# Optimization experiments

Hardware: AMD Instinct MI355X
Metric: run time of the kernel (lower is better)

Reference implementation:

```python
import math
import jax, jax.numpy as jnp
from jax import lax
import numpy as np

D_MODEL = 1024
BATCH = 8
SEQ = 2048
DEPTH = 1

PLE_DIM = 256
Q_BLOCK = 128

NSA_HEADS = 8
NSA_GROUPS = 2
NSA_HPG = NSA_HEADS // NSA_GROUPS
HEAD_DIM = 64
CMP_BLOCK = 32
CMP_STRIDE = 16
CMP_HIDDEN = 256
SEL_BLOCK = 64
SEL_TOPK = 8
WINDOW = 512
SEL_FORCE = 1.0e4

DIFF_HEADS = 4
DIFF_DH = 64
DIFF_VDIM = 2 * DIFF_DH

PEER_HEADS = 8
PEER_NKEYS = 128
PEER_NEXPERTS = PEER_NKEYS * PEER_NKEYS
PEER_DKEY = 256
PEER_TOPK = 16
PEER_CHUNK = 128

NSA_WIDTH = NSA_HEADS * HEAD_DIM
NSA_KV = NSA_GROUPS * HEAD_DIM
DIFF_QK = DIFF_HEADS * DIFF_DH
DIFF_WIDTH = DIFF_HEADS * DIFF_VDIM
IN_SPLITS = (NSA_WIDTH, 6 * NSA_KV, 3 * NSA_HEADS, 2 * DIFF_QK, 2 * DIFF_QK, DIFF_WIDTH, D_MODEL, D_MODEL)
IN_COLS = NSA_WIDTH + 6 * NSA_KV + 3 * NSA_HEADS + 4 * DIFF_QK + DIFF_WIDTH + 2 * D_MODEL

DEEPNORM_ALPHA = (2.0 * DEPTH) ** 0.25
DEEPNORM_BETA = (8.0 * DEPTH) ** -0.25
NEG = -1.0e30


def alibi_slopes(n):
    return jnp.exp2(-8.0 * jnp.arange(1, n + 1, dtype=jnp.float32) / n)


def layer_norm(x, g, b, eps=1e-5):
    xf = x.astype(jnp.float32)
    mu = jnp.mean(xf, axis=-1, keepdims=True)
    var = jnp.mean(jnp.square(xf - mu), axis=-1, keepdims=True)
    return ((xf - mu) * lax.rsqrt(var + eps) * g.astype(jnp.float32) + b.astype(jnp.float32)).astype(x.dtype)


def masked_softmax(s, mask):
    s = jnp.where(mask, s, NEG)
    m = jnp.max(s, axis=-1, keepdims=True)
    e = jnp.where(mask, jnp.exp(s - m), 0.0)
    return e / jnp.maximum(jnp.sum(e, axis=-1, keepdims=True), 1e-30)


def compress_kv(kv, pos_emb, w1, w2):
    S = kv.shape[2]
    nc = (S - CMP_BLOCK) // CMP_STRIDE + 1
    idx = jnp.arange(nc)[:, None] * CMP_STRIDE + jnp.arange(CMP_BLOCK)[None, :]
    blocks = kv[:, :, idx] + pos_emb
    flat = blocks.reshape(blocks.shape[:3] + (CMP_BLOCK * HEAD_DIM,))
    return jax.nn.gelu(flat @ w1, approximate=False) @ w2


def cmp_to_sel_weights(nc, n_sel):
    c0 = jnp.arange(nc)[:, None] * CMP_STRIDE
    s0 = jnp.arange(n_sel)[None, :] * SEL_BLOCK
    ov = jnp.minimum(c0 + CMP_BLOCK, s0 + SEL_BLOCK) - jnp.maximum(c0, s0)
    return jnp.clip(ov, 0, None).astype(jnp.float32) / CMP_BLOCK


def token_mixers(h, w_in, cmp_pos_k, cmp_pos_v, cmp_k_w1, cmp_k_w2, cmp_v_w1, cmp_v_w2,
                 lam_q1, lam_k1, lam_q2, lam_k2, diff_norm_g, w_branch_nsa, w_branch_diff, w_out, layer_idx):
    B, S, _ = h.shape
    dt = h.dtype
    f32 = jnp.float32
    nq = S // Q_BLOCK
    proj = h @ w_in
    cuts = np.cumsum(IN_SPLITS)[:-1].tolist()
    q_n, kv_n, g_n, q_d, k_d, v_d, gate_a, gate_b = jnp.split(proj, cuts, axis=-1)

    q_n = q_n.reshape(B, S, NSA_GROUPS, NSA_HPG, HEAD_DIM).transpose(0, 2, 3, 1, 4) * (HEAD_DIM ** -0.5)
    kv_n = kv_n.reshape(B, S, 6, NSA_GROUPS, HEAD_DIM).transpose(2, 0, 3, 1, 4)
    k_c, v_c, k_s, v_s, k_w, v_w = [kv_n[j] for j in range(6)]
    kc = compress_kv(k_c, cmp_pos_k, cmp_k_w1, cmp_k_w2)
    vc = compress_kv(v_c, cmp_pos_v, cmp_v_w1, cmp_v_w2)
    nc = kc.shape[2]
    c_end = jnp.arange(nc) * CMP_STRIDE + (CMP_BLOCK - 1)
    n_sel = S // SEL_BLOCK
    k_sel = min(SEL_TOPK, n_sel)
    sel_w = cmp_to_sel_weights(nc, n_sel)
    ks_blk = k_s.reshape(B, NSA_GROUPS, n_sel, SEL_BLOCK, HEAD_DIM)
    vs_blk = v_s.reshape(B, NSA_GROUPS, n_sel, SEL_BLOCK, HEAD_DIM)
    kw_pad = jnp.pad(k_w, ((0, 0), (0, 0), (WINDOW, 0), (0, 0)))
    vw_pad = jnp.pad(v_w, ((0, 0), (0, 0), (WINDOW, 0), (0, 0)))
    gates_n = jax.nn.sigmoid(g_n.reshape(B, nq, Q_BLOCK, NSA_GROUPS, NSA_HPG, 3)).transpose(1, 0, 3, 4, 2, 5)
    slopes_n = alibi_slopes(NSA_HEADS).reshape(NSA_GROUPS, NSA_HPG)[None, :, :, None, None]
    q_n_blk = jnp.moveaxis(q_n.reshape(B, NSA_GROUPS, NSA_HPG, nq, Q_BLOCK, HEAD_DIM), 3, 0)
    bi = jnp.arange(B)[:, None, None, None]
    gi = jnp.arange(NSA_GROUPS)[None, :, None, None]

    q_d = q_d.reshape(B, S, 2, DIFF_HEADS, DIFF_DH) * (DIFF_DH ** -0.5)
    k_d = k_d.reshape(B, S, 2, DIFF_HEADS, DIFF_DH)
    q1_blk = jnp.moveaxis(q_d[:, :, 0].transpose(0, 2, 1, 3).reshape(B, DIFF_HEADS, nq, Q_BLOCK, DIFF_DH), 2, 0)
    q2_blk = jnp.moveaxis(q_d[:, :, 1].transpose(0, 2, 1, 3).reshape(B, DIFF_HEADS, nq, Q_BLOCK, DIFF_DH), 2, 0)
    k1 = k_d[:, :, 0].transpose(0, 2, 1, 3)
    k2 = k_d[:, :, 1].transpose(0, 2, 1, 3)
    v_d = v_d.reshape(B, S, DIFF_HEADS, DIFF_VDIM).transpose(0, 2, 1, 3)
    lam_init = 0.8 - 0.6 * math.exp(-0.3 * layer_idx)
    lam = (jnp.exp(jnp.sum(lam_q1.astype(f32) * lam_k1.astype(f32)))
           - jnp.exp(jnp.sum(lam_q2.astype(f32) * lam_k2.astype(f32))) + lam_init)
    slopes_d = alibi_slopes(DIFF_HEADS)[None, :, None, None]
    key_pos = jnp.arange(S)
    norm_g = diff_norm_g.astype(f32)

    def block(args):
        i, qn, gn, qa, qb = args
        t = i * Q_BLOCK + jnp.arange(Q_BLOCK)
        dist_c = (t[:, None] - c_end[None, :]).astype(f32)
        s = jnp.einsum('bghqd,bgcd->bghqc', qn, kc).astype(f32) - slopes_n * dist_c
        p_cmp = masked_softmax(s, dist_c >= 0)
        o_cmp = jnp.einsum('bghqc,bgcd->bghqd', p_cmp.astype(dt), vc)
        imp = jnp.einsum('bghqc,cj->bgqj', p_cmp, sel_w)
        jb = jnp.arange(n_sel)[None, :]
        cur = (t // SEL_BLOCK)[:, None]
        allowed = jb * SEL_BLOCK <= t[:, None]
        forced = (jb == 0) | (jb == cur) | (jb == cur - 1)
        score = jnp.where(forced, SEL_FORCE, jnp.where(allowed, imp, -SEL_FORCE))
        _, sel = lax.top_k(score, k_sel)
        L = k_sel * SEL_BLOCK
        ks = ks_blk[bi, gi, sel].reshape(B, NSA_GROUPS, Q_BLOCK, L, HEAD_DIM)
        vs = vs_blk[bi, gi, sel].reshape(B, NSA_GROUPS, Q_BLOCK, L, HEAD_DIM)
        pos = (sel[..., None] * SEL_BLOCK + jnp.arange(SEL_BLOCK)).reshape(B, NSA_GROUPS, Q_BLOCK, L)
        dist_s = (t[None, None, :, None] - pos).astype(f32)[:, :, None]
        s = jnp.einsum('bghqd,bgqld->bghql', qn, ks).astype(f32) - slopes_n * dist_s
        o_slc = jnp.einsum('bghql,bgqld->bghqd', masked_softmax(s, dist_s >= 0).astype(dt), vs)
        kw = lax.dynamic_slice_in_dim(kw_pad, i * Q_BLOCK, WINDOW + Q_BLOCK, axis=2)
        vw = lax.dynamic_slice_in_dim(vw_pad, i * Q_BLOCK, WINDOW + Q_BLOCK, axis=2)
        wpos = i * Q_BLOCK - WINDOW + jnp.arange(WINDOW + Q_BLOCK)
        dist_w = t[:, None] - wpos[None, :]
        mask_w = (dist_w >= 0) & (dist_w < WINDOW) & (wpos[None, :] >= 0)
        s = jnp.einsum('bghqd,bgld->bghql', qn, kw).astype(f32) - slopes_n * dist_w.astype(f32)
        o_win = jnp.einsum('bghql,bgld->bghqd', masked_softmax(s, mask_w).astype(dt), vw)
        o_nsa = gn[..., 0:1] * o_cmp + gn[..., 1:2] * o_slc + gn[..., 2:3] * o_win
        o_nsa = o_nsa.transpose(0, 3, 1, 2, 4).reshape(B, Q_BLOCK, NSA_WIDTH)
        dist_d = (t[:, None] - key_pos[None, :]).astype(f32)
        mask_d = dist_d >= 0
        bias = -slopes_d * dist_d
        a1 = masked_softmax(jnp.einsum('bhqd,bhkd->bhqk', qa, k1).astype(f32) + bias, mask_d)
        a2 = masked_softmax(jnp.einsum('bhqd,bhkd->bhqk', qb, k2).astype(f32) + bias, mask_d)
        o = jnp.einsum('bhqk,bhkv->bhqv', (a1 - lam * a2).astype(dt), v_d).astype(f32)
        o = o * lax.rsqrt(jnp.mean(o * o, axis=-1, keepdims=True) + 1e-5) * norm_g * (1.0 - lam_init)
        o_diff = o.astype(dt).transpose(0, 2, 1, 3).reshape(B, Q_BLOCK, DIFF_WIDTH)
        return o_nsa, o_diff

    o_nsa, o_diff = lax.map(block, (jnp.arange(nq), q_n_blk, gates_n, q1_blk, q2_blk))
    o_nsa = jnp.moveaxis(o_nsa, 0, 1).reshape(B, S, NSA_WIDTH)
    o_diff = jnp.moveaxis(o_diff, 0, 1).reshape(B, S, DIFF_WIDTH)
    merged = (jax.nn.sigmoid(gate_a) * (o_nsa @ w_branch_nsa)
              + jax.nn.sigmoid(gate_b) * (o_diff @ w_branch_diff))
    return merged @ w_out


def peer_ffn(h, wq, subkeys1, subkeys2, u_tab, v_tab):
    B, S, D = h.shape
    f32 = jnp.float32
    q = (h @ wq).reshape(B, S, PEER_HEADS, 2, PEER_DKEY // 2)
    s1 = jnp.einsum('bshc,kc->bshk', q[:, :, :, 0], subkeys1).astype(f32)
    s2 = jnp.einsum('bshc,kc->bshk', q[:, :, :, 1], subkeys2).astype(f32)
    v1, i1 = lax.top_k(s1, PEER_TOPK)
    v2, i2 = lax.top_k(s2, PEER_TOPK)
    cand = (v1[..., :, None] + v2[..., None, :]).reshape(B, S, PEER_HEADS, PEER_TOPK * PEER_TOPK)
    cid = (i1[..., :, None] * PEER_NKEYS + i2[..., None, :]).reshape(B, S, PEER_HEADS, PEER_TOPK * PEER_TOPK)
    sc, pick = lax.top_k(cand, PEER_TOPK)
    eid = jnp.take_along_axis(cid, pick, axis=-1)
    g = jax.nn.softmax(sc, axis=-1).astype(h.dtype)
    n_chunk = (B * S) // PEER_CHUNK
    xs = h.reshape(n_chunk, PEER_CHUNK, D)
    es = eid.reshape(n_chunk, PEER_CHUNK, PEER_HEADS, PEER_TOPK)
    gs = g.reshape(n_chunk, PEER_CHUNK, PEER_HEADS, PEER_TOPK)

    def chunk(args):
        xc, ec, gc = args
        u = u_tab[ec]
        v = v_tab[ec]
        a = jax.nn.gelu(jnp.einsum('cd,chkd->chk', xc, u), approximate=False)
        return jnp.einsum('chk,chkd->cd', gc * a, v)

    return lax.map(chunk, (xs, es, gs)).reshape(B, S, D)


def setup_inputs(seed: int = 0) -> dict:
    key = jax.random.key(seed)
    ks = jax.random.split(key, 32)
    f32 = jnp.float32
    L = DEPTH

# ... rest of the reference not shown
```

## Files before the change

### kernel.hip

```cpp
#include <hip/hip_runtime.h>
#include <hip/hip_cooperative_groups.h>
#include <cstdio>
#include <cstring>
namespace cg = cooperative_groups;

#ifndef PHASE_MASK
#define PHASE_MASK 0x7ff
#endif
#ifndef REPEAT_MASK
#define REPEAT_MASK 0
#endif
#ifndef PROBE_SEL
#define PROBE_SEL 3
#endif
#ifndef EXTRA_SYNCS
#define EXTRA_SYNCS 0
#endif
#ifndef MULTI_LAUNCH
#define MULTI_LAUNCH 0
#endif

#define DI __device__ __forceinline__
typedef short bf16x8 __attribute__((ext_vector_type(8)));
typedef short s16x4 __attribute__((ext_vector_type(4)));
typedef float f32x16 __attribute__((ext_vector_type(16)));
typedef float f32x4 __attribute__((ext_vector_type(4)));
typedef float f32x2 __attribute__((ext_vector_type(2)));
typedef unsigned u32x4 __attribute__((ext_vector_type(4)));
typedef unsigned u32x2 __attribute__((ext_vector_type(2)));
typedef __bf16 bf2_t __attribute__((ext_vector_type(2)));
typedef unsigned short bf16_t;

#define MFMA(a, b, c) __builtin_amdgcn_mfma_f32_32x32x16_bf16((a), (b), (c), 0, 0, 0)

constexpr int T = 16384, SEQ = 2048, DM = 1024;
constexpr int NTHR = 512;
constexpr int PJ = 2176;
constexpr int NPHASE = 11;
constexpr size_t MiB = 1u << 20;
constexpr size_t WS_WINR = 0, WS_WGATE = 6 * MiB, WS_WBN = 10 * MiB, WS_WBD = 11 * MiB, WS_WOUT = 12 * MiB, WS_WQ = 14 * MiB,
                 WS_WPG = 18 * MiB, WS_WPP = 20 * MiB, WS_CW1K = 21 * MiB, WS_CW1V = 22 * MiB, WS_SMALL = 23 * MiB,
                 WS_XB = 24 * MiB, WS_R = 56 * MiB;
constexpr size_t SM_CW2K = WS_SMALL, SM_CW2V = WS_SMALL + 32768, SM_SK1 = WS_SMALL + 65536, SM_SK2 = WS_SMALL + 98304,
                 SM_CBIAS = WS_SMALL + 131072  , SM_LAM = SM_CBIAS + 32768, SM_BAR = SM_LAM + 1024;
constexpr size_t R_PROJ = WS_R, R_VT = WS_R + 68 * MiB, R_HID = WS_R + 92 * MiB, R_KC = WS_R + 94 * MiB, R_VCT = R_KC + 262144,
                 R_ONSA = WS_R + 95 * MiB, R_ODIFF = WS_R + 111 * MiB;
constexpr size_t R_MERGED = WS_R, R_UB = WS_R + 32 * MiB, R_VB = WS_R + 64 * MiB, R_EID = WS_R + 96 * MiB, R_GW = WS_R + 104 * MiB;
constexpr size_t R_UB8 = WS_R + 32 * MiB, R_VB8 = WS_R + 48 * MiB, R_USC = WS_R + 64 * MiB, R_VSC = R_USC + 65536;
constexpr size_t WS_H1 = 184 * MiB;
constexpr int LDS_BYTES = 147456;
constexpr float LN_ALPHA = 1.189207115f;
constexpr float NEGBIG = -1.0e30f;
constexpr float MINIT = -1.0e9f;

struct TJob { const float* src; bf16_t* dst; int ld, col0, ncols, npad, K, tile0; };
constexpr int MAXJOBS = 24;
struct Params {
  const float* in[28];
  float* out;
  unsigned char* ws;
  TJob jobs[MAXJOBS];
  int njobs, ntiles_t, ph_lo, ph_hi;
};

DI unsigned pack2(float a, float b) { f32x2 v = {a, b}; return __builtin_bit_cast(unsigned, __builtin_convertvector(v, bf2_t)); }
DI bf16_t f2bf(float a) { return (bf16_t)(pack2(a, 0.f) & 0xffffu); }
DI float sigmoidf_(float x) { return 1.f / (1.f + __expf(-x)); }
DI float geluf_(float x) { return 0.5f * x * (1.f + erff(x * 0.70710678118f)); }
DI float bflo(unsigned w) { return __uint_as_float(w << 16); }
DI float bfhi(unsigned w) { return __uint_as_float(w & 0xffff0000u); }
DI int crow_(int i, int h) { return (i & 3) + 8 * (i >> 2) + 4 * h; }
DI u32x4 cvt8(f32x4 a, f32x4 b) { u32x4 r; r[0] = pack2(a[0], a[1]); r[1] = pack2(a[2], a[3]); r[2] = pack2(b[0], b[1]); r[3] = pack2(b[2], b[3]); return r; }
DI f32x16 zero16() { f32x16 z; for (int i = 0; i < 16; ++i) z[i] = 0.f; return z; }

template <int TM, int TN, bool DEEP = true, class AL, class BL>
DI void gemm_kloop(f32x16 (&acc)[TM][TN], const int nk, AL aload, BL bload, unsigned char* smem) {
  constexpr int BM = 128 * TM, BN = 64 * TN;
  constexpr int STAGE = (BM + BN) * 144;
  const int tid = threadIdx.x, lane = tid & 63, w = tid >> 6, wr = w >> 1, wc = w & 1, l32 = lane & 31, h = lane >> 5;
  u32x4 ra0[2 * TM], rb0[TN], ra1[2 * TM], rb1[TN];
#define GLOAD(RA, RB, KT) { _Pragma("unroll") for (int i = 0; i < 2 * TM; ++i) { int c = tid + i * NTHR; RA[i] = aload(c >> 3, (c & 7) * 8, (KT)); } \
                            _Pragma("unroll") for (int i = 0; i < TN; ++i) { int c = tid + i * NTHR; RB[i] = bload(c >> 3, (c & 7) * 8, (KT)); } }
#define LSTORE(RA, RB, ST) { unsigned char* dA_ = smem + (ST) * STAGE; \
                            _Pragma("unroll") for (int i = 0; i < 2 * TM; ++i) { int c = tid + i * NTHR; *(u32x4*)(dA_ + (c >> 3) * 144 + (c & 7) * 16) = RA[i]; } \
                            _Pragma("unroll") for (int i = 0; i < TN; ++i) { int c = tid + i * NTHR; *(u32x4*)(dA_ + BM * 144 + (c >> 3) * 144 + (c & 7) * 16) = RB[i]; } }
#define COMPUTE(ST) { const unsigned char* sA = smem + (ST) * STAGE; const unsigned char* sB = sA + BM * 144; \
    _Pragma("unroll") for (int ks = 0; ks < 4; ++ks) { bf16x8 a[TM], b[TN]; \
      _Pragma("unroll") for (int tm = 0; tm < TM; ++tm) a[tm] = *(const bf16x8*)(sA + (wr * TM * 32 + tm * 32 + l32) * 144 + (ks * 2 + h) * 16); \
      _Pragma("unroll") for (int tn = 0; tn < TN; ++tn) b[tn] = *(const bf16x8*)(sB + (wc * TN * 32 + tn * 32 + l32) * 144 + (ks * 2 + h) * 16); \
      _Pragma("unroll") for (int tm = 0; tm < TM; ++tm) _Pragma("unroll") for (int tn = 0; tn < TN; ++tn) acc[tm][tn] = MFMA(a[tm], b[tn], acc[tm][tn]); } }
  if (!DEEP) {
    GLOAD(ra0, rb0, 0);
    __syncthreads();
    LSTORE(ra0, rb0, 0);
    __syncthreads();
    for (int kt = 0; kt < nk; ++kt) {
      const int cur = kt & 1;
      if (kt + 1 < nk) GLOAD(ra0, rb0, kt + 1);
      COMPUTE(cur);
      if (kt + 1 < nk) LSTORE(ra0, rb0, cur ^ 1);
      __syncthreads();
    }
    return;
  }
  GLOAD(ra0, rb0, 0);
  if (nk > 1) GLOAD(ra1, rb1, 1);
  __syncthreads();
  LSTORE(ra0, rb0, 0);
  __syncthreads();
  for (int kt = 0; kt < nk; kt += 2) {
    if (kt + 2 < nk) GLOAD(ra0, rb0, kt + 2);
    COMPUTE(0);
    if (kt + 1 < nk) LSTORE(ra1, rb1, 1);
    __syncthreads();
    if (kt + 1 >= nk) break;
    if (kt + 3 < nk) GLOAD(ra1, rb1, kt + 3);
    COMPUTE(1);
    if (kt + 2 < nk) LSTORE(ra0, rb0, 0);
    __syncthreads();
  }
#undef GLOAD
#undef LSTORE
#undef COMPUTE
}
template <int TM, int TN, class F>
DI void gemm_epi(f32x16 (&acc)[TM][TN], F f) {
  const int tid = threadIdx.x, lane = tid & 63, w = tid >> 6, wr = w >> 1, wc = w & 1, l32 = lane & 31, h = lane >> 5;
#pragma unroll
  for (int tm = 0; tm < TM; ++tm)
#pragma unroll
    for (int tn = 0; tn < TN; ++tn)
#pragma unroll
      for (int g = 0; g < 4; ++g)
        f(wr * TM * 32 + tm * 32 + 8 * g + 4 * h, wc * TN * 32 + tn * 32 + l32, acc[tm][tn][4 * g], acc[tm][tn][4 * g + 1], acc[tm][tn][4 * g + 2], acc[tm][tn][4 * g + 3]);
}
template <int TM, int TN, class F>
DI void gemm_epi_rows(f32x16 (&acc)[TM][TN], unsigned char* smem, F f) {
  const int tid = threadIdx.x, lane = tid & 63, w = tid >> 6, wr = w >> 1, wc = w & 1, l32 = lane & 31, h = lane >> 5;
  constexpr int RS = TN * 32 + 4;
  float* st = (float*)smem + w * (32 * RS);
#pragma unroll
  for (int tm = 0; tm < TM; ++tm) {
#pragma unroll
    for (int tn = 0; tn < TN; ++tn)
#pragma unroll
      for (int i = 0; i < 16; ++i) st[crow_(i, h) * RS + tn * 32 + l32] = acc[tm][tn][i];
    __builtin_amdgcn_s_waitcnt(0xc07f);
    constexpr int C4 = TN * 8;
#pragma unroll
    for (int i = 0; i < (32 * C4) / 64; ++i) {
      const int idx = i * 64 + lane, row = idx / C4, c4 = idx % C4;
      const f32x4 v = *(const f32x4*)(st + row * RS + c4 * 4);
      f(wr * TM * 32 + tm * 32 + row, wc * TN * 32 + c4 * 4, v);
    }
    __builtin_amdgcn_s_waitcnt(0xc07f);
  }
}
template <int TM, int TN, class F>
DI void gemm_epi_cols(f32x16 (&acc)[TM][TN], unsigned char* smem, F f) {
  const int tid = threadIdx.x, lane = tid & 63, w = tid >> 6, wr = w >> 1, wc = w & 1, l32 = lane & 31, h = lane >> 5;
  constexpr int RS = TN * 32 + 4;
  float* st = (float*)smem + w * (32 * RS);
#pragma unroll
  for (int tm = 0; tm < TM; ++tm) {
#pragma unroll
    for (int tn = 0; tn < TN; ++tn)
#pragma unroll
      for (int i = 0; i < 16; ++i) st[crow_(i, h) * RS + tn * 32 + l32] = acc[tm][tn][i];
    __builtin_amdgcn_s_waitcnt(0xc07f);
#pragma unroll
    for (int i = 0; i < TN * 2; ++i) {
      const int idx = i * 64 + lane, col = idx % (TN * 32), rg = idx / (TN * 32);
      float v[8];
#pragma unroll
      for (int r = 0; r < 8; ++r) v[r] = st[(rg * 8 + r) * RS + col];
      f(wr * TM * 32 + tm * 32 + rg * 8, wc * TN * 32 + col, v);
    }
    __builtin_amdgcn_s_waitcnt(0xc07f);
  }
}
template <int TM, int TN>
DI void zero_acc(f32x16 (&acc)[TM][TN]) {
#pragma unroll
  for (int a = 0; a < TM; ++a)
#pragma unroll
    for (int b = 0; b < TN; ++b) acc[a][b] = zero16();
}
DI u32x4 ldg16(const bf16_t* p) { return *(const u32x4*)p; }

DI void phase_prep(const Params& P, unsigned char* smem) {
  const int tid = threadIdx.x;
  float* tl = (float*)smem;
  for (int tile = blockIdx.x; tile < P.ntiles_t; tile += gridDim.x) {
    int j = 0;
    while (j + 1 < P.njobs && P.jobs[j + 1].tile0 <= tile) ++j;
    const float* src = P.jobs[j].src; bf16_t* dst = P.jobs[j].dst;
    const int ld = P.jobs[j].ld, col0 = P.jobs[j].col0, ncols = P.jobs[j].ncols, K = P.jobs[j].K;
    const int lt = tile - P.jobs[j].tile0, nkt = K >> 6, nt = lt / nkt, k0 = (lt - nt * nkt) << 6;
    __syncthreads();
#pragma unroll
    for (int i = 0; i < 8; ++i) {
      int idx = tid + i * NTHR, kk = idx >> 6, nn = idx & 63, n = nt * 64 + nn;
      tl[kk * 65 + nn] = (n < ncols) ? src[(size_t)(k0 + kk) * ld + col0 + n] : 0.f;
// ... 597 lines not shown
        [&](int r, int ko, int kt) { return ldg16(wq + (size_t)(n0 + r) * DM + kt * 64 + ko); }, smem);
      gemm_epi<2, 2>(acc, [&](int m, int n, float v0, float v1, float v2, float v3) {
        bf16_t* d = (bf16_t*)smem + m * 136 + n;
        d[0] = f2bf(v0); d[136] = f2bf(v1); d[272] = f2bf(v2); d[408] = f2bf(v3);
      });
      {
        const bf16_t* sk = (const bf16_t*)(P.ws + (half ? SM_SK2 : SM_SK1));
#pragma unroll
        for (int i = 0; i < 4; ++i) {
          const int c = tid + i * NTHR;
          *(u32x4*)(smem + 69632 + (c >> 4) * 272 + (c & 15) * 16) = ldg16(sk + (c >> 4) * 128 + (c & 15) * 8);
        }
      }
      __syncthreads();
      float tv[16];
#pragma unroll
      for (int k = 0; k < 16; ++k) tv[k] = -3.0e38f;
#pragma unroll 1
      for (int ktp = 0; ktp < 2; ++ktp) {
        f32x16 st[2]; st[0] = zero16(); st[1] = zero16();
#pragma unroll 2
        for (int ks = 0; ks < 8; ++ks) {
          const bf16x8 qf = *(const bf16x8*)(smem + (w * 32 + l32) * 272 + (ks * 2 + h) * 16);
#pragma unroll
          for (int kk = 0; kk < 2; ++kk) {
            const bf16x8 a = *(const bf16x8*)(smem + 69632 + ((ktp * 2 + kk) * 32 + l32) * 272 + (ks * 2 + h) * 16);
            st[kk] = MFMA(a, qf, st[kk]);
          }
        }
#pragma unroll
        for (int kk = 0; kk < 2; ++kk)
#pragma unroll
          for (int i = 0; i < 16; ++i) {
            const unsigned key = (unsigned)((ktp * 2 + kk) * 32 + crow(i, h));
            bubble16(tv, __uint_as_float((__float_as_uint(st[kk][i]) & ~127u) | key));
          }
      }
      float pv[16];
#pragma unroll
      for (int k = 0; k < 16; ++k) pv[k] = __shfl_xor(tv[k], 32);
#pragma unroll
      for (int k = 0; k < 16; ++k) bubble16(tv, pv[k]);
#pragma unroll
      for (int k = 0; k < 16; ++k) top[half][k] = tv[k];
    }
#pragma unroll
    for (int k = 0; k < 16; ++k) { idxb[k] = (unsigned char)(__float_as_uint(top[0][k]) & 127u); idxb[16 + k] = (unsigned char)(__float_as_uint(top[1][k]) & 127u); }
    float tv[16];
#pragma unroll
    for (int k = 0; k < 16; ++k) tv[k] = -3.0e38f;
#pragma unroll
    for (int a = 0; a < 16; ++a)
#pragma unroll
      for (int bb = 0; bb < 16; ++bb)
        if ((a + 1) * (bb + 1) <= 16) {
          const float sum = __uint_as_float(__float_as_uint(top[0][a]) & ~127u) + __uint_as_float(__float_as_uint(top[1][bb]) & ~127u);
          bubble16(tv, __uint_as_float((__float_as_uint(sum) & ~255u) | (unsigned)(a * 16 + bb)));
        }
    float e[16], es = 0.f;
    const float mx = __uint_as_float(__float_as_uint(tv[0]) & ~255u);
#pragma unroll
    for (int k = 0; k < 16; ++k) { e[k] = __expf(__uint_as_float(__float_as_uint(tv[k]) & ~255u) - mx); es += e[k]; }
    const float inv = 1.f / es;
    if (h == 0) {
      const size_t base = ((size_t)(m0 + w * 32 + l32) * 8 + hd) * 16;
#pragma unroll
      for (int k = 0; k < 16; ++k) {
        const unsigned code = __float_as_uint(tv[k]) & 255u;
        u32x2 rc = {(unsigned)idxb[code >> 4] * 128u + (unsigned)idxb[16 + (code & 15)], __float_as_uint(e[k] * inv)};
        rec[base + k] = rc;
      }
    }
    __syncthreads();
  }
}

template <int TK>
DI void gather_batch(const unsigned char* ub, const unsigned char* vb, const float* usc, const float* vsc, const u32x2* srt,
                     int base, int n, const f32x2 (&x)[8], f32x2 (&acc)[8], int lane, int sub, bool b5, bool b4, bool b3) {
#pragma unroll 1
  for (int i = 0; i < n; i += 8) {
    const bool valid = (i + sub) < n;
    const u32x2 rc = srt[base + (valid ? i + sub : 0)];
    const int my_e = (int)rc[0];
    const float gate = valid ? __uint_as_float(rc[1]) : 0.f;
    u32x4 ur[8], vr[8];
#pragma unroll
    for (int e = 0; e < 8; ++e) {
      const int id = __builtin_amdgcn_readlane(my_e, 8 * e);
      ur[e] = *(const u32x4*)(ub + (size_t)id * 1024 + lane * 16);
    }
#pragma unroll
    for (int e = 0; e < 8; ++e) {
      const int id = __builtin_amdgcn_readlane(my_e, 8 * e);
      vr[e] = *(const u32x4*)(vb + (size_t)id * 1024 + lane * 16);
    }
    const float su = usc[my_e], sv = vsc[my_e];
    float d[8];
#pragma unroll
    for (int e = 0; e < 8; ++e) {
      f32x2 sacc = f32x2{0.f, 0.f};
#pragma unroll
      for (int k = 0; k < 4; ++k) {
        sacc = __builtin_elementwise_fma(__builtin_amdgcn_cvt_pk_f32_fp8((int)ur[e][k], false), x[2 * k], sacc);
        sacc = __builtin_elementwise_fma(__builtin_amdgcn_cvt_pk_f32_fp8((int)ur[e][k], true), x[2 * k + 1], sacc);
      }
      d[e] = sacc[0] + sacc[1];
    }
    float r4[4], r2[2];
#pragma unroll
    for (int k = 0; k < 4; ++k) { const float keep = b5 ? d[k + 4] : d[k], send = b5 ? d[k] : d[k + 4]; r4[k] = keep + __shfl_xor(send, 32); }
#pragma unroll
    for (int k = 0; k < 2; ++k) { const float keep = b4 ? r4[k + 2] : r4[k], send = b4 ? r4[k] : r4[k + 2]; r2[k] = keep + __shfl_xor(send, 16); }
    float r1;
    { const float keep = b3 ? r2[1] : r2[0], send = b3 ? r2[0] : r2[1]; r1 = keep + __shfl_xor(send, 8); }
    r1 += __shfl_xor(r1, 4); r1 += __shfl_xor(r1, 2); r1 += __shfl_xor(r1, 1);
    const float wv = gate * geluf_(r1 * su) * sv;
#pragma unroll
    for (int e = 0; e < 8; ++e) {
      const float wt = __builtin_bit_cast(float, __builtin_amdgcn_readlane(__builtin_bit_cast(int, wv), 8 * e));
      const f32x2 w2 = f32x2{wt, wt};
#pragma unroll
      for (int k = 0; k < 4; ++k) {
        acc[2 * k] = __builtin_elementwise_fma(__builtin_amdgcn_cvt_pk_f32_fp8((int)vr[e][k], false), w2, acc[2 * k]);
        acc[2 * k + 1] = __builtin_elementwise_fma(__builtin_amdgcn_cvt_pk_f32_fp8((int)vr[e][k], true), w2, acc[2 * k + 1]);
      }
    }
  }
}
DI void phase_gather(const Params& P, unsigned char* smem) {
  const int tid = threadIdx.x, lane = tid & 63, w = __builtin_amdgcn_readfirstlane(tid >> 6);
  const unsigned char* ub = P.ws + R_UB8;
  const unsigned char* vb = P.ws + R_VB8;
  const float* usc = (const float*)(P.ws + R_USC);
  const float* vsc = (const float*)(P.ws + R_VSC);
  const float* gam = P.in[24]; const float* bet = P.in[25];
  bf16_t* hb = (bf16_t*)(P.ws + WS_XB);
  const int sub = (lane >> 3) & 7;
  const bool b5 = (lane & 32) != 0, b4 = (lane & 16) != 0, b3 = (lane & 8) != 0;
  unsigned char* wbase = smem + w * 5120;
  u32x2* srt = (u32x2*)wbase;
  int* cnt = (int*)(wbase + 4096);
  int* off = (int*)(wbase + 4096 + 256);
  int* cur = (int*)(wbase + 4096 + 512);
  __syncthreads();
  for (int grp = blockIdx.x * 8 + w; grp < T / 4; grp += gridDim.x * 8) {
    const int tok0 = grp * 4;
    f32x2 x[4][8], acc[4][8];
#pragma unroll
    for (int tk = 0; tk < 4; ++tk) {
      const u32x2* rec = (const u32x2*)(P.ws + R_EID) + (size_t)(tok0 + tk) * 128;
      const u32x2 r0 = rec[lane], r1 = rec[64 + lane];
      if (lane < 16) cnt[tk * 16 + lane] = 0;
      const int c0 = (int)(r0[0] >> 10), c1 = (int)(r1[0] >> 10);
      atomicAdd(&cnt[tk * 16 + c0], 1); atomicAdd(&cnt[tk * 16 + c1], 1);
      if (lane < 16) {
        int sacc = 0;
        for (int j = 0; j < 16; ++j) sacc += (j < lane) ? cnt[tk * 16 + j] : 0;
        off[tk * 16 + lane] = sacc; cur[tk * 16 + lane] = sacc;
      }
      const int p0 = atomicAdd(&cur[tk * 16 + c0], 1);
      srt[tk * 128 + p0] = r0;
      const int p1 = atomicAdd(&cur[tk * 16 + c1], 1);
      srt[tk * 128 + p1] = r1;
      const float* rin = (const float*)(P.ws + WS_H1) + (size_t)(tok0 + tk) * DM + lane * 16;
#pragma unroll
      for (int i = 0; i < 4; ++i) { const f32x4 a = *(const f32x4*)(rin + i * 4); x[tk][2 * i] = f32x2{a[0], a[1]}; x[tk][2 * i + 1] = f32x2{a[2], a[3]}; }
#pragma unroll
      for (int k = 0; k < 8; ++k) acc[tk][k] = f32x2{0.f, 0.f};
    }
    __builtin_amdgcn_s_waitcnt(0xc07f);
#pragma unroll 1
    for (int c = 0; c < 16; ++c) {
#pragma unroll
      for (int tk = 0; tk < 4; ++tk) {
        const int n = __builtin_amdgcn_readfirstlane(cnt[tk * 16 + c]);
        const int base = __builtin_amdgcn_readfirstlane(off[tk * 16 + c]);
        gather_batch<0>(ub, vb, usc, vsc, srt + tk * 128, base, n, x[tk], acc[tk], lane, sub, b5, b4, b3);
      }
    }
#pragma unroll
    for (int tk = 0; tk < 4; ++tk) {
      float* r = P.out + (size_t)(tok0 + tk) * DM + lane * 16;
      float y[16];
      float s = 0.f;
#pragma unroll
      for (int k = 0; k < 8; ++k) { y[2 * k] = acc[tk][k][0] + LN_ALPHA * x[tk][k][0]; y[2 * k + 1] = acc[tk][k][1] + LN_ALPHA * x[tk][k][1]; s += y[2 * k] + y[2 * k + 1]; }
      const float mu = wave_sum(s) * (1.f / 1024.f);
      float ss = 0.f;
#pragma unroll
      for (int k = 0; k < 16; ++k) { const float dd = y[k] - mu; ss += dd * dd; }
      const float rs = rsqrtf(wave_sum(ss) * (1.f / 1024.f) + 1.0e-5f);
      f32x4 o[4];
#pragma unroll
      for (int i = 0; i < 4; ++i) {
        const int cc = lane * 16 + i * 4;
        const f32x4 gg = *(const f32x4*)(gam + cc), bb = *(const f32x4*)(bet + cc);
#pragma unroll
        for (int k = 0; k < 4; ++k) o[i][k] = (y[i * 4 + k] - mu) * rs * gg[k] + bb[k];
        *(f32x4*)(r + i * 4) = o[i];
      }
      *(u32x4*)(hb + (size_t)(tok0 + tk) * DM + lane * 16) = cvt8(o[0], o[1]);
      *(u32x4*)(hb + (size_t)(tok0 + tk) * DM + lane * 16 + 8) = cvt8(o[2], o[3]);
    }
  }
}

DI void phase_final(const Params& P, unsigned char* smem, const bool dry) {
  const bf16_t* hb = (const bf16_t*)(P.ws + WS_XB);
  const bf16_t* wpg = (const bf16_t*)(P.ws + WS_WPG);
  const bf16_t* wpp = (const bf16_t*)(P.ws + WS_WPP);
  const float* pp = P.in[1];
  for (int tile = blockIdx.x; tile < 64 * 8; tile += gridDim.x) {
    const int mt = tile >> 3, nt = tile & 7, m0 = mt * 256, n0 = nt * 128;
    f32x16 ag[2][2], ap[2][2]; zero_acc(ag); zero_acc(ap);
    gemm_kloop<2, 2>(ag, 16,
      [&](int r, int ko, int kt) { return ldg16(hb + (size_t)(m0 + r) * DM + kt * 64 + ko); },
      [&](int r, int ko, int kt) { return ldg16(wpg + (size_t)(n0 + r) * DM + kt * 64 + ko); }, smem);
    gemm_kloop<2, 2>(ap, 4,
      [&](int r, int ko, int kt) { const float* s = pp + (size_t)(m0 + r) * 256 + kt * 64 + ko; return cvt8(*(const f32x4*)s, *(const f32x4*)(s + 4)); },
      [&](int r, int ko, int kt) { return ldg16(wpp + (size_t)(n0 + r) * 256 + kt * 64 + ko); }, smem);
#pragma unroll
    for (int tm = 0; tm < 2; ++tm)
#pragma unroll
      for (int tn = 0; tn < 2; ++tn)
#pragma unroll
        for (int i = 0; i < 16; ++i) ag[tm][tn][i] = sigmoidf_(ag[tm][tn][i]) * ap[tm][tn][i];
    gemm_epi_rows<2, 2>(ag, smem, [&](int m, int n, f32x4 v) {
      const size_t o = (size_t)(m0 + m) * DM + n0 + n;
      const f32x4 hv = *(const f32x4*)(P.out + o);
      float* dst = dry ? (float*)(P.ws + WS_H1) : P.out;
      *(f32x4*)(dst + o) = hv + v;
    });
  }
}

DI void grid_barrier(unsigned* ctr, unsigned target) {
  asm volatile("s_waitcnt vmcnt(0)" ::: "memory");
  __syncthreads();
  if (threadIdx.x == 0) {
    __builtin_amdgcn_fence(__ATOMIC_RELEASE, "agent");
    asm volatile("s_waitcnt vmcnt(0)" ::: "memory");
    __hip_atomic_fetch_add(ctr, 1u, __ATOMIC_RELAXED, __HIP_MEMORY_SCOPE_AGENT);
    unsigned sp = 0;
    while (__hip_atomic_load(ctr, __ATOMIC_RELAXED, __HIP_MEMORY_SCOPE_AGENT) < target) {
      __builtin_amdgcn_s_sleep(1);
      if (++sp > (1u << 24)) break;
    }
    __builtin_amdgcn_fence(__ATOMIC_ACQUIRE, "agent");
    asm volatile("s_waitcnt vmcnt(0)" ::: "memory");
  }
  __syncthreads();
}

__global__ void __launch_bounds__(NTHR) mk_fwd(Params P) {
  extern __shared__ __attribute__((aligned(16))) unsigned char smem[];
  cg::grid_group grid = cg::this_grid();
  unsigned* bar_ctr = (unsigned*)(P.ws + SM_BAR);
  if (P.ph_lo > 1000) grid.sync();
  if ((PHASE_MASK & (1 << 0)) && P.ph_lo <= 0 && 0 < P.ph_hi) {
    if (P.ph_lo < 0) grid_barrier(bar_ctr, (unsigned)(0 - P.ph_lo) * gridDim.x);
    for (int rep = 0; rep < (((REPEAT_MASK >> 0) & 1) ? 2 : 1); ++rep) phase_prep(P, smem);
    asm volatile("" ::: "memory");
  }
  if ((PHASE_MASK & (1 << 1)) && P.ph_lo <= 1 && 1 < P.ph_hi) {
    if (P.ph_lo < 1) grid_barrier(bar_ctr, (unsigned)(1 - P.ph_lo) * gridDim.x);
    for (int rep = 0; rep < (((REPEAT_MASK >> 1) & 1) ? 2 : 1); ++rep) phase_inproj(P, smem);
    asm volatile("" ::: "memory");
  }
  if ((PHASE_MASK & (1 << 2)) && P.ph_lo <= 2 && 2 < P.ph_hi) {
    if (P.ph_lo < 2) grid_barrier(bar_ctr, (unsigned)(2 - P.ph_lo) * gridDim.x);
    for (int rep = 0; rep < (((REPEAT_MASK >> 2) & 1) ? 2 : 1); ++rep) phase_cmp1(P, smem);
    asm volatile("" ::: "memory");
  }
  if ((PHASE_MASK & (1 << 3)) && P.ph_lo <= 3 && 3 < P.ph_hi) {
    if (P.ph_lo < 3) grid_barrier(bar_ctr, (unsigned)(3 - P.ph_lo) * gridDim.x);
    for (int rep = 0; rep < (((REPEAT_MASK >> 3) & 1) ? 2 : 1); ++rep) phase_cmp2(P, smem);
    asm volatile("" ::: "memory");
  }
  if ((PHASE_MASK & (1 << 4)) && P.ph_lo <= 4 && 4 < P.ph_hi) {
    if (P.ph_lo < 4) grid_barrier(bar_ctr, (unsigned)(4 - P.ph_lo) * gridDim.x);
    for (int rep = 0; rep < (((REPEAT_MASK >> 4) & 1) ? 2 : 1); ++rep) phase_attn(P, smem, rep == 0 ? 3 : PROBE_SEL);
    asm volatile("" ::: "memory");
  }
  if ((PHASE_MASK & (1 << 5)) && P.ph_lo <= 5 && 5 < P.ph_hi) {
    if (P.ph_lo < 5) grid_barrier(bar_ctr, (unsigned)(5 - P.ph_lo) * gridDim.x);
    for (int rep = 0; rep < (((REPEAT_MASK >> 5) & 1) ? 2 : 1); ++rep) phase_merge(P, smem);
    asm volatile("" ::: "memory");
  }
  if ((PHASE_MASK & (1 << 6)) && P.ph_lo <= 6 && 6 < P.ph_hi) {
    if (P.ph_lo < 6) grid_barrier(bar_ctr, (unsigned)(6 - P.ph_lo) * gridDim.x);
    for (int rep = 0; rep < (((REPEAT_MASK >> 6) & 1) ? 2 : 1); ++rep) phase_outproj(P, smem);
    asm volatile("" ::: "memory");
  }
  if ((PHASE_MASK & (1 << 7)) && P.ph_lo <= 7 && 7 < P.ph_hi) {
    if (P.ph_lo < 7) grid_barrier(bar_ctr, (unsigned)(7 - P.ph_lo) * gridDim.x);
    for (int rep = 0; rep < (((REPEAT_MASK >> 7) & 1) ? 2 : 1); ++rep) phase_ln1(P);
    asm volatile("" ::: "memory");
  }
  if ((PHASE_MASK & (1 << 8)) && P.ph_lo <= 8 && 8 < P.ph_hi) {
    if (P.ph_lo < 8) grid_barrier(bar_ctr, (unsigned)(8 - P.ph_lo) * gridDim.x);
    for (int rep = 0; rep < (((REPEAT_MASK >> 8) & 1) ? 2 : 1); ++rep) phase_route(P, smem);
    asm volatile("" ::: "memory");
  }
  if ((PHASE_MASK & (1 << 9)) && P.ph_lo <= 9 && 9 < P.ph_hi) {
    if (P.ph_lo < 9) grid_barrier(bar_ctr, (unsigned)(9 - P.ph_lo) * gridDim.x);
    for (int rep = 0; rep < (((REPEAT_MASK >> 9) & 1) ? 2 : 1); ++rep) phase_gather(P, smem);
    asm volatile("" ::: "memory");
  }
  if ((PHASE_MASK & (1 << 10)) && P.ph_lo <= 10 && 10 < P.ph_hi) {
    if (P.ph_lo < 10) grid_barrier(bar_ctr, (unsigned)(10 - P.ph_lo) * gridDim.x);
    for (int rep = 0; rep < (((REPEAT_MASK >> 10) & 1) ? 2 : 1); ++rep) phase_final(P, smem, (((REPEAT_MASK >> 10) & 1) != 0) && rep == 0);
    for (int xs = 0; xs < EXTRA_SYNCS; ++xs) grid_barrier(bar_ctr, (unsigned)(11 + xs - P.ph_lo) * gridDim.x);
    asm volatile("" ::: "memory");
  }
}

static void add_job(Params& p, const float* src, size_t dst_off, int ld, int col0, int ncols, int npad, int K) {
  TJob& j = p.jobs[p.njobs++];
  j.src = src; j.dst = (bf16_t*)(p.ws + dst_off); j.ld = ld; j.col0 = col0; j.ncols = ncols; j.npad = npad; j.K = K; j.tile0 = p.ntiles_t;
  p.ntiles_t += (npad / 64) * (K / 64);
}

extern "C" void kernel_launch(void* const* d_in, const int* in_sizes, int n_in, void* d_out, int out_size, void* d_ws, size_t ws_size, hipStream_t stream) {
  static int grid = 0;
  if (grid == 0) {
    int dev = 0, cus = 0, per_cu = 0;
    hipGetDevice(&dev);
    hipDeviceGetAttribute(&cus, hipDeviceAttributeMultiprocessorCount, dev);
    hipFuncSetAttribute((const void*)mk_fwd, hipFuncAttributeMaxDynamicSharedMemorySize, LDS_BYTES);
    hipOccupancyMaxActiveBlocksPerMultiprocessor(&per_cu, (const void*)mk_fwd, NTHR, LDS_BYTES);
    if (per_cu < 1) { fprintf(stderr, "occupancy query returned %d\n", per_cu); per_cu = 1; }
    grid = cus * per_cu;
    (void)hipGetLastError();
  }
  Params p;
  memset(&p, 0, sizeof(p));
  for (int i = 0; i < 28; ++i) p.in[i] = (const float*)d_in[i];
  p.out = (float*)d_out; p.ws = (unsigned char*)d_ws;
  const float* w_in = p.in[2];
  const size_t e2 = 2;
  add_job(p, w_in, WS_WINR + e2 * 0 * 1024, 4888, 0, 512, 512, 1024);
  add_job(p, w_in, WS_WINR + e2 * 512 * 1024, 4888, 512, 128, 128, 1024);
  add_job(p, w_in, WS_WINR + e2 * 640 * 1024, 4888, 768, 128, 128, 1024);
  add_job(p, w_in, WS_WINR + e2 * 768 * 1024, 4888, 1024, 128, 128, 1024);
  add_job(p, w_in, WS_WINR + e2 * 896 * 1024, 4888, 640, 128, 128, 1024);
  add_job(p, w_in, WS_WINR + e2 * 1024 * 1024, 4888, 1304, 512, 512, 1024);
  add_job(p, w_in, WS_WINR + e2 * 1536 * 1024, 4888, 1816, 512, 512, 1024);
  add_job(p, w_in, WS_WINR + e2 * 2048 * 1024, 4888, 1280, 24, 128, 1024);
  add_job(p, w_in, WS_WINR + e2 * 2176 * 1024, 4888, 896, 128, 128, 1024);
  add_job(p, w_in, WS_WINR + e2 * 2304 * 1024, 4888, 1152, 128, 128, 1024);
  add_job(p, w_in, WS_WINR + e2 * 2432 * 1024, 4888, 2328, 512, 512, 1024);
  add_job(p, w_in, WS_WGATE, 4888, 2840, 2048, 2048, 1024);
  add_job(p, p.in[14], WS_WBN, 1024, 0, 1024, 1024, 512);
  add_job(p, p.in[15], WS_WBD, 1024, 0, 1024, 1024, 512);
  add_job(p, p.in[16], WS_WOUT, 1024, 0, 1024, 1024, 1024);
  add_job(p, p.in[19], WS_WQ, 2048, 0, 2048, 2048, 1024);
  add_job(p, p.in[27], WS_WPG, 1024, 0, 1024, 1024, 1024);
  add_job(p, p.in[26], WS_WPP, 1024, 0, 1024, 1024, 256);
  add_job(p, p.in[5], WS_CW1K, 256, 0, 256, 256, 2048);
  add_job(p, p.in[7], WS_CW1V, 256, 0, 256, 256, 2048);
  add_job(p, p.in[6], SM_CW2K, 64, 0, 64, 64, 256);
  add_job(p, p.in[8], SM_CW2V, 64, 0, 64, 64, 256);
#if MULTI_LAUNCH
  for (int ph = 0; ph < NPHASE; ++ph) {
    p.ph_lo = ph; p.ph_hi = ph + 1;
    hipLaunchKernelGGL(mk_fwd, dim3(grid), dim3(NTHR), LDS_BYTES, stream, p);
  }
#else
  p.ph_lo = 0; p.ph_hi = NPHASE;
  (void)hipMemsetAsync((char*)d_ws + SM_BAR, 0, 256, stream);
  void* args[] = {&p};
  hipError_t e = hipLaunchCooperativeKernel((const void*)mk_fwd, dim3(grid), dim3(NTHR), args, LDS_BYTES, stream);
  if (e != hipSuccess) fprintf(stderr, "cooperative launch failed: %s (grid %d)\n", hipGetErrorString(e), grid);
#endif
}
```

Measured before the change: 1.602 ms.

## Use hierarchical per-XCD grid barrier and coarsen gather expert buckets

Replaces the single global atomic-counter grid barrier between phases with a two-level barrier. Blocks first synchronise within their XCD, then one leader per XCD joins a top-level counter, with generation counters, a timeout flag and a small LDS state slot. The aim is less contention on one global counter at each of the ten phase boundaries. Separately, the PEER gather now buckets expert records into 8 groups by shifting by 11 instead of 16 groups by shifting by 10, cutting per-bucket loop overhead at the cost of coarser ordering. The barrier adds complexity and relies on the XCC id register and spin timeouts.

```diff
diff --git a/kernel.hip b/kernel.hip
--- a/kernel.hip
+++ b/kernel.hip
@@ -48,7 +48,8 @@
 constexpr size_t R_MERGED = WS_R, R_UB = WS_R + 32 * MiB, R_VB = WS_R + 64 * MiB, R_EID = WS_R + 96 * MiB, R_GW = WS_R + 104 * MiB;
 constexpr size_t R_UB8 = WS_R + 32 * MiB, R_VB8 = WS_R + 48 * MiB, R_USC = WS_R + 64 * MiB, R_VSC = R_USC + 65536;
 constexpr size_t WS_H1 = 184 * MiB;
-constexpr int LDS_BYTES = 147456;
+constexpr int LDS_GEMM = 147456;
+constexpr int LDS_BYTES = LDS_GEMM + 64;
 constexpr float LN_ALPHA = 1.189207115f;
 constexpr float NEGBIG = -1.0e30f;
 constexpr float MINIT = -1.0e9f;
@@ -952,7 +953,7 @@
       const u32x2* rec = (const u32x2*)(P.ws + R_EID) + (size_t)(tok0 + tk) * 128;
       const u32x2 r0 = rec[lane], r1 = rec[64 + lane];
       if (lane < 16) cnt[tk * 16 + lane] = 0;
-      const int c0 = (int)(r0[0] >> 10), c1 = (int)(r1[0] >> 10);
+      const int c0 = (int)(r0[0] >> 11), c1 = (int)(r1[0] >> 11);
       atomicAdd(&cnt[tk * 16 + c0], 1); atomicAdd(&cnt[tk * 16 + c1], 1);
       if (lane < 16) {
         int sacc = 0;
@@ -971,7 +972,7 @@
     }
     __builtin_amdgcn_s_waitcnt(0xc07f);
 #pragma unroll 1
-    for (int c = 0; c < 16; ++c) {
+    for (int c = 0; c < 8; ++c) {
 #pragma unroll
       for (int tk = 0; tk < 4; ++tk) {
         const int n = __builtin_amdgcn_readfirstlane(cnt[tk * 16 + c]);
@@ -1035,6 +1036,76 @@
   }
 }
 
+#define XB_TMO      128
+#define XB_XCNT(j)  (256  + 64 * (j))
+#define XB_XSUB(j)  (1280 + 64 * (j))
+#define XB_XGEN(j)  (2304 + 64 * (j))
+#define XB_TOP      3328
+#define XB_TOPGEN   3392
+#define XCD_BAR_WORDS 3456
+#define XB_SPIN_CAP (1u << 18)
+#define LAS __attribute__((address_space(3)))
+
+__device__ __forceinline__ unsigned xb_ld(unsigned* p)              { return __hip_atomic_load(p, __ATOMIC_RELAXED, __HIP_MEMORY_SCOPE_AGENT); }
+__device__ __forceinline__ unsigned xb_add(unsigned* p, unsigned v) { return __hip_atomic_fetch_add(p, v, __ATOMIC_RELAXED, __HIP_MEMORY_SCOPE_AGENT); }
+__device__ __forceinline__ unsigned xb_xcc_id() { return (unsigned)__builtin_amdgcn_s_getreg((3 << 11) | 20) & 0xFu; }
+#define XB_SPIN(cond, bar) do { unsigned _sp = 0; while (cond) { __builtin_amdgcn_s_sleep(1); \
+    if ((++_sp & 255u) == 0u) { if (xb_ld(&(bar)[XB_TMO])) break; if (_sp > XB_SPIN_CAP) { atomicAdd(&(bar)[XB_TMO], 1u); break; } } } } while (0)
+
+struct XcdBarrier {
+    unsigned* bar; unsigned x;
+    volatile LAS unsigned* st;
+};
+
+__device__ __forceinline__ XcdBarrier xcd_barrier_post(unsigned* bar, volatile LAS unsigned* st) {
+    XcdBarrier b; b.bar = bar; b.x = xb_xcc_id(); b.st = st;
+    if (threadIdx.x == 0) (void)xb_add(&bar[XB_XCNT(b.x)], 1u);
+    return b;
+}
+__device__ __forceinline__ void xcd_barrier_complete(unsigned* bar, unsigned x, unsigned& nloc, unsigned& nx) {
+    const unsigned G = gridDim.x * gridDim.y * gridDim.z;
+    unsigned sum, cnt, mine, sp = 0u;
+    for (;;) {
+        sum = 0u; cnt = 0u; mine = 0u;
+#pragma unroll
+        for (unsigned j = 0; j < 16; ++j) { const unsigned c = xb_ld(&bar[XB_XCNT(j)]); sum += c; cnt += (c > 0u) ? 1u : 0u; mine = (j == x) ? c : mine; }
+        if (sum == G) break;
+        __builtin_amdgcn_s_sleep(1);
+        if ((++sp & 255u) == 0u) { if (xb_ld(&bar[XB_TMO])) break; if (sp > XB_SPIN_CAP) { atomicAdd(&bar[XB_TMO], 1u); break; } }
+    }
+    nloc = mine > 0u ? mine : 1u; nx = cnt > 0u ? cnt : 1u;
+}
+
+__device__ __forceinline__ void xcd_barrier(const XcdBarrier& b) {
+    asm volatile("s_waitcnt vmcnt(0)" ::: "memory");
+    __syncthreads();
+    if (threadIdx.x == 0) {
+        unsigned* bar = b.bar;
+        __builtin_amdgcn_s_waitcnt(0);
+        unsigned nloc = b.st[0], nx = b.st[1];
+        if (nloc == 0u) { xcd_barrier_complete(bar, b.x, nloc, nx); b.st[0] = nloc; b.st[1] = nx; }
+        const unsigned old = xb_add(&bar[XB_XSUB(b.x)], 1u);
+        const unsigned gen = old / nloc;
+        if (old + 1u == (gen + 1u) * nloc) {
+            __builtin_amdgcn_fence(__ATOMIC_RELEASE, "agent");
+            asm volatile("s_waitcnt vmcnt(0)" ::: "memory");
+            const unsigned og = xb_add(&bar[XB_TOP], 1u);
+            const unsigned tg = og / nx;
+            if (og + 1u == (tg + 1u) * nx) xb_add(&bar[XB_TOPGEN], 1u);
+            else XB_SPIN(xb_ld(&bar[XB_TOPGEN]) == tg, bar);
+            __builtin_amdgcn_fence(__ATOMIC_ACQUIRE, "agent");
+            xb_add(&bar[XB_XGEN(b.x)], 1u);
+            asm volatile("s_waitcnt vmcnt(0)" ::: "memory");
+        } else {
+            XB_SPIN(xb_ld(&bar[XB_XGEN(b.x)]) == gen, bar);
+            __builtin_amdgcn_fence(__ATOMIC_ACQUIRE, "agent");
+            asm volatile("s_waitcnt vmcnt(0)" ::: "memory");
+        }
+    }
+    __syncthreads();
+}
+
+
 DI void grid_barrier(unsigned* ctr, unsigned target) {
   asm volatile("s_waitcnt vmcnt(0)" ::: "memory");
   __syncthreads();
@@ -1058,60 +1129,68 @@
   cg::grid_group grid = cg::this_grid();
   unsigned* bar_ctr = (unsigned*)(P.ws + SM_BAR);
   if (P.ph_lo > 1000) grid.sync();
+  XcdBarrier xb;
+  {
+    volatile LAS unsigned* stw = (volatile LAS unsigned*)(smem + LDS_GEMM);
+    if (threadIdx.x == 0) { stw[0] = 0u; stw[1] = 0u; stw[2] = 0u; stw[3] = 0u; }
+    __syncthreads();
+    if (P.ph_hi - P.ph_lo > 1) xb = xcd_barrier_post(bar_ctr, stw);
+    else { xb.bar = bar_ctr; xb.x = 0; xb.st = stw; }
+  }
   if ((PHASE_MASK & (1 << 0)) && P.ph_lo <= 0 && 0 < P.ph_hi) {
-    if (P.ph_lo < 0) grid_barrier(bar_ctr, (unsigned)(0 - P.ph_lo) * gridDim.x);
+    if (P.ph_lo < 0) xcd_barrier(xb);
     for (int rep = 0; rep < (((REPEAT_MASK >> 0) & 1) ? 2 : 1); ++rep) phase_prep(P, smem);
     asm volatile("" ::: "memory");
   }
   if ((PHASE_MASK & (1 << 1)) && P.ph_lo <= 1 && 1 < P.ph_hi) {
-    if (P.ph_lo < 1) grid_barrier(bar_ctr, (unsigned)(1 - P.ph_lo) * gridDim.x);
+    if (P.ph_lo < 1) xcd_barrier(xb);
     for (int rep = 0; rep < (((REPEAT_MASK >> 1) & 1) ? 2 : 1); ++rep) phase_inproj(P, smem);
     asm volatile("" ::: "memory");
   }
   if ((PHASE_MASK & (1 << 2)) && P.ph_lo <= 2 && 2 < P.ph_hi) {
-    if (P.ph_lo < 2) grid_barrier(bar_ctr, (unsigned)(2 - P.ph_lo) * gridDim.x);
+    if (P.ph_lo < 2) xcd_barrier(xb);
     for (int rep = 0; rep < (((REPEAT_MASK >> 2) & 1) ? 2 : 1); ++rep) phase_cmp1(P, smem);
     asm volatile("" ::: "memory");
   }
   if ((PHASE_MASK & (1 << 3)) && P.ph_lo <= 3 && 3 < P.ph_hi) {
-    if (P.ph_lo < 3) grid_barrier(bar_ctr, (unsigned)(3 - P.ph_lo) * gridDim.x);
+    if (P.ph_lo < 3) xcd_barrier(xb);
     for (int rep = 0; rep < (((REPEAT_MASK >> 3) & 1) ? 2 : 1); ++rep) phase_cmp2(P, smem);
     asm volatile("" ::: "memory");
   }
   if ((PHASE_MASK & (1 << 4)) && P.ph_lo <= 4 && 4 < P.ph_hi) {
-    if (P.ph_lo < 4) grid_barrier(bar_ctr, (unsigned)(4 - P.ph_lo) * gridDim.x);
+    if (P.ph_lo < 4) xcd_barrier(xb);
     for (int rep = 0; rep < (((REPEAT_MASK >> 4) & 1) ? 2 : 1); ++rep) phase_attn(P, smem, rep == 0 ? 3 : PROBE_SEL);
     asm volatile("" ::: "memory");
   }
   if ((PHASE_MASK & (1 << 5)) && P.ph_lo <= 5 && 5 < P.ph_hi) {
-    if (P.ph_lo < 5) grid_barrier(bar_ctr, (unsigned)(5 - P.ph_lo) * gridDim.x);
+    if (P.ph_lo < 5) xcd_barrier(xb);
     for (int rep = 0; rep < (((REPEAT_MASK >> 5) & 1) ? 2 : 1); ++rep) phase_merge(P, smem);
     asm volatile("" ::: "memory");
   }
   if ((PHASE_MASK & (1 << 6)) && P.ph_lo <= 6 && 6 < P.ph_hi) {
-    if (P.ph_lo < 6) grid_barrier(bar_ctr, (unsigned)(6 - P.ph_lo) * gridDim.x);
+    if (P.ph_lo < 6) xcd_barrier(xb);
     for (int rep = 0; rep < (((REPEAT_MASK >> 6) & 1) ? 2 : 1); ++rep) phase_outproj(P, smem);
     asm volatile("" ::: "memory");
   }
   if ((PHASE_MASK & (1 << 7)) && P.ph_lo <= 7 && 7 < P.ph_hi) {
-    if (P.ph_lo < 7) grid_barrier(bar_ctr, (unsigned)(7 - P.ph_lo) * gridDim.x);
+    if (P.ph_lo < 7) xcd_barrier(xb);
     for (int rep = 0; rep < (((REPEAT_MASK >> 7) & 1) ? 2 : 1); ++rep) phase_ln1(P);
     asm volatile("" ::: "memory");
   }
   if ((PHASE_MASK & (1 << 8)) && P.ph_lo <= 8 && 8 < P.ph_hi) {
-    if (P.ph_lo < 8) grid_barrier(bar_ctr, (unsigned)(8 - P.ph_lo) * gridDim.x);
+    if (P.ph_lo < 8) xcd_barrier(xb);
     for (int rep = 0; rep < (((REPEAT_MASK >> 8) & 1) ? 2 : 1); ++rep) phase_route(P, smem);
     asm volatile("" ::: "memory");
   }
   if ((PHASE_MASK & (1 << 9)) && P.ph_lo <= 9 && 9 < P.ph_hi) {
-    if (P.ph_lo < 9) grid_barrier(bar_ctr, (unsigned)(9 - P.ph_lo) * gridDim.x);
+    if (P.ph_lo < 9) xcd_barrier(xb);
     for (int rep = 0; rep < (((REPEAT_MASK >> 9) & 1) ? 2 : 1); ++rep) phase_gather(P, smem);
     asm volatile("" ::: "memory");
   }
   if ((PHASE_MASK & (1 << 10)) && P.ph_lo <= 10 && 10 < P.ph_hi) {
-    if (P.ph_lo < 10) grid_barrier(bar_ctr, (unsigned)(10 - P.ph_lo) * gridDim.x);
+    if (P.ph_lo < 10) xcd_barrier(xb);
     for (int rep = 0; rep < (((REPEAT_MASK >> 10) & 1) ? 2 : 1); ++rep) phase_final(P, smem, (((REPEAT_MASK >> 10) & 1) != 0) && rep == 0);
-    for (int xs = 0; xs < EXTRA_SYNCS; ++xs) grid_barrier(bar_ctr, (unsigned)(11 + xs - P.ph_lo) * gridDim.x);
+    for (int xs = 0; xs < EXTRA_SYNCS; ++xs) xcd_barrier(xb);
     asm volatile("" ::: "memory");
   }
 }
@@ -1169,7 +1248,7 @@
   }
 #else
   p.ph_lo = 0; p.ph_hi = NPHASE;
-  (void)hipMemsetAsync((char*)d_ws + SM_BAR, 0, 256, stream);
+  (void)hipMemsetAsync((char*)d_ws + SM_BAR, 0, XCD_BAR_WORDS * 4, stream);
   void* args[] = {&p};
   hipError_t e = hipLaunchCooperativeKernel((const void*)mk_fwd, dim3(grid), dim3(NTHR), args, LDS_BYTES, stream);
   if (e != hipSuccess) fprintf(stderr, "cooperative launch failed: %s (grid %d)\n", hipGetErrorString(e), grid);
```

Result: faster. 1.451 ms (-9.4%).
